# Kernel tuning notes

Hardware: AMD Instinct MI355X
Metric: run time of the kernel (lower is better)

## Reference

```python
import math, functools
import jax, jax.numpy as jnp
from jax import lax
import numpy as np

D_MODEL = 1024
BATCH = 4
SEQ = 4096
DEPTH = 4
DEC_BATCH = 8
DEC_SEQ = 64
PAST_LEN = 1024

CHUNK = 64
Q_BLOCK = 128
HEAD_DIM = 64
D_RWKV = D_MODEL // 2
N_RWKV_HEADS = D_RWKV // HEAD_DIM
LORA_DECAY = 64
LORA_ICLR = 64
N_DIFF_HEADS = D_MODEL // (4 * HEAD_DIM)
D_DIFF = N_DIFF_HEADS * 2 * HEAD_DIM
PLE_DIM = 256
NORM_EPS = 1e-6
GN_EPS = 64e-5
SUBLN_EPS = 1e-5
NEG_INF = -1e30
SHIFT_COLS = 3 * D_RWKV + LORA_DECAY + LORA_ICLR
RWKV_SIZES = (D_RWKV, D_RWKV, D_RWKV, LORA_DECAY, LORA_ICLR)
IN_SIZES = (SHIFT_COLS, D_RWKV, D_DIFF, D_DIFF, D_DIFF, D_DIFF, D_MODEL, D_MODEL)
IN_COLS = SHIFT_COLS + D_RWKV + 4 * D_DIFF + 2 * D_MODEL


def _split_points(sizes):
    return [int(s) for s in np.cumsum(sizes)[:-1]]


def rms_norm(x, g, eps=NORM_EPS):
    xf = x.astype(jnp.float32)
    y = xf * lax.rsqrt(jnp.mean(xf * xf, axis=-1, keepdims=True) + eps)
    return (y * g.astype(jnp.float32)).astype(x.dtype)


def head_group_norm(o, g, b):
    mu = jnp.mean(o, axis=-1, keepdims=True)
    var = jnp.mean(jnp.square(o - mu), axis=-1, keepdims=True)
    hn = o.shape[-2:]
    y = (o - mu) * lax.rsqrt(var + GN_EPS)
    y = y * g.astype(jnp.float32).reshape(hn) + b.astype(jnp.float32).reshape(hn)
    return y.reshape(o.shape[:-2] + (hn[0] * hn[1],))


def alibi_slopes():
    return jnp.asarray([2.0 ** (-8.0 * (h + 1) / N_DIFF_HEADS) for h in range(N_DIFF_HEADS)], dtype=jnp.float32)


def diff_attend(q, k, v, q_pos, k_pos, lam):
    s = jnp.einsum('bqhmd,bkhmd->bhmqk', q, k).astype(jnp.float32) * (HEAD_DIM ** -0.5)
    dist = jnp.abs(q_pos[:, None] - k_pos[None, :]).astype(jnp.float32)
    bias = -alibi_slopes()[:, None, None] * dist
    allowed = (k_pos[None, :] // CHUNK) <= (q_pos[:, None] // CHUNK)
    s = jnp.where(allowed, s + bias[:, None], NEG_INF)
    p = jax.nn.softmax(s, axis=-1)
    attn = p[:, :, 0] - lam * p[:, :, 1]
    return jnp.einsum('bhqk,bkhe->bqhe', attn.astype(v.dtype), v)


def prompt_attention(q, k, v, lam):
    b, t = q.shape[:2]
    nb = t // Q_BLOCK
    pos = jnp.arange(t, dtype=jnp.int32)
    qb = jnp.moveaxis(q.reshape((b, nb, Q_BLOCK) + q.shape[2:]), 1, 0)
    pb = pos.reshape(nb, Q_BLOCK)
    ob = lax.map(lambda blk: diff_attend(blk[0], k, v, blk[1], pos, lam), (qb, pb))
    return jnp.moveaxis(ob, 0, 1).reshape((b, t) + ob.shape[3:])


def sample_attention(q, k, v, lam, k_cache, v_cache):
    past, t = k_cache.shape[1], q.shape[1]
    k_all = jnp.concatenate([k_cache.astype(k.dtype), k], axis=1)
    v_all = jnp.concatenate([v_cache.astype(v.dtype), v], axis=1)
    k_pos = jnp.arange(past + t, dtype=jnp.int32)
    return diff_attend(q, k_all, v_all, k_pos[past:], k_pos, lam)


def wkv_scan(r, w, k, v, kk, a, s0):
    def step(S, inp):
        r_t, w_t, k_t, v_t, kk_t, a_t = inp
        S = (S * w_t[:, :, None, :]
             - jnp.einsum('bhvk,bhk->bhv', S, kk_t)[..., None] * (kk_t * a_t)[:, :, None, :]
             + v_t[..., :, None] * k_t[:, :, None, :])
        return S, jnp.einsum('bhvk,bhk->bhv', S, r_t)
    xs = tuple(jnp.moveaxis(u, 1, 0) for u in (r, w, k, v, kk, a))
    s_final, o = lax.scan(step, s0, xs)
    return jnp.moveaxis(o, 0, 1), s_final


def trunk_layer(x, p_emb, lp, layer_idx, shift_prev, wkv_prev, attend):
    b, t, _ = x.shape
    f32 = jnp.float32
    h = rms_norm(x, lp['norm_g'])
    z = h @ lp['w_in']
    z_shift, gate_r, q, k, v, gate_a, mg_r, mg_a = jnp.split(z, _split_points(IN_SIZES), axis=-1)

    z_prev = jnp.concatenate([shift_prev[:, None, :].astype(z.dtype), z_shift[:, :-1]], axis=1)
    zs = z_shift + (z_prev - z_shift) * lp['shift_mu']
    r_, k_, v_, wd, ad = jnp.split(zs, _split_points(RWKV_SIZES), axis=-1)
    w_log = -jax.nn.softplus(-(lp['decay_w0'] + jnp.tanh(wd) @ lp['decay_w2']).astype(f32)) - 0.5
    decay = jnp.exp(-jnp.exp(w_log))
    a = jax.nn.sigmoid((lp['iclr_a0'] + ad @ lp['iclr_a2']).astype(f32))

    def heads(u):
        return u.astype(f32).reshape(b, t, N_RWKV_HEADS, HEAD_DIM)

    kk = heads(k_ * lp['k_k'])
    kk = kk / jnp.maximum(jnp.sqrt(jnp.sum(kk * kk, axis=-1, keepdims=True)), 1e-12)
    kf = k_.astype(f32) * (1.0 + (a - 1.0) * lp['k_a'].astype(f32))
    rh, kh, vh, ah = heads(r_), heads(kf), heads(v_), heads(a)
    o_r, wkv_new = wkv_scan(rh, heads(decay), kh, vh, kk, ah, wkv_prev.astype(f32))
    bonus = jnp.sum(rh * kh * lp['r_k'].astype(f32), axis=-1, keepdims=True) * vh
    o_r = head_group_norm(o_r, lp['lnx_g'], lp['lnx_b']) + bonus.reshape(b, t, D_RWKV)
    o_r = o_r.astype(x.dtype) * jax.nn.silu(gate_r)

    qh = rms_norm(q.reshape(b, t, N_DIFF_HEADS, 2, HEAD_DIM), lp['q_norm_g'])
    kh_a = rms_norm(k.reshape(b, t, N_DIFF_HEADS, 2, HEAD_DIM), lp['k_norm_g'])
    vh_a = v.reshape(b, t, N_DIFF_HEADS, 2 * HEAD_DIM)
    lam_init = 0.8 - 0.6 * math.exp(-0.3 * layer_idx)
    lam = (jnp.exp(jnp.sum(lp['lambda_q1'].astype(f32) * lp['lambda_k1'].astype(f32)))
           - jnp.exp(jnp.sum(lp['lambda_q2'].astype(f32) * lp['lambda_k2'].astype(f32))) + lam_init)
    o_a = attend(qh, kh_a, vh_a, lam)
    o_a = rms_norm(o_a, lp['subln_g'], SUBLN_EPS) * (1.0 - lam_init)
    o_a = o_a.reshape(b, t, D_DIFF) * jax.nn.silu(gate_a)

    u = jax.nn.sigmoid(mg_r) * (o_r @ lp['w_br_r']) + jax.nn.sigmoid(mg_a) * (o_a @ lp['w_br_a'])
    x = x + u @ lp['w_out']
    e = p_emb @ lp['ple_w']
    x = x + e * jax.nn.sigmoid(rms_norm(x, lp['ple_norm_g']) @ lp['ple_gate_w'])
    return x, kh_a, vh_a, wkv_new.astype(x.dtype), z_shift[:, -1]


def setup_inputs(seed: int = 0) -> dict:
    key = jax.random.key(seed)
    ks = iter(jax.random.split(key, 48))
    f32 = jnp.float32

    def nrm(shape, scale):
        return jax.random.normal(next(ks), shape, f32) * scale

    L = DEPTH
    return {
        'x_prompt': nrm((BATCH, SEQ, D_MODEL), 1.0),
        'x_sample': nrm((DEC_BATCH, DEC_SEQ, D_MODEL), 1.0),
        'p_prompt': nrm((DEPTH, BATCH, SEQ, PLE_DIM), 1.0),
        'p_sample': nrm((DEPTH, DEC_BATCH, DEC_SEQ, PLE_DIM), 1.0),
        'cache_k': nrm((L, DEC_BATCH, PAST_LEN, N_DIFF_HEADS, 2, HEAD_DIM), 1.0),
        'cache_v': nrm((L, DEC_BATCH, PAST_LEN, N_DIFF_HEADS, 2 * HEAD_DIM), 1.0),
        'state_wkv': nrm((L, DEC_BATCH, N_RWKV_HEADS, HEAD_DIM, HEAD_DIM), 0.5),
        'state_shift': nrm((L, DEC_BATCH, SHIFT_COLS), 1.0),
        'norm_g': 1.0 + nrm((L, D_MODEL), 0.02),
        'w_in': nrm((L, D_MODEL, IN_COLS), D_MODEL ** -0.5),
        'shift_mu': jax.random.uniform(next(ks), (L, SHIFT_COLS), f32),
        'decay_w0': jax.random.uniform(next(ks), (L, D_RWKV), f32, -3.0, 0.0),
        'decay_w2': nrm((L, LORA_DECAY, D_RWKV), 0.5 * LORA_DECAY ** -0.5),
        'iclr_a0': nrm((L, D_RWKV), 0.5),
        'iclr_a2': nrm((L, LORA_ICLR, D_RWKV), 0.5 * LORA_ICLR ** -0.5),
        'k_k': 0.85 + nrm((L, D_RWKV), 0.05),
        'k_a': 1.0 + nrm((L, D_RWKV), 0.05),
        'r_k': nrm((L, N_RWKV_HEADS, HEAD_DIM), 0.1),
        'lnx_g': 1.0 + nrm((L, D_RWKV), 0.02),
        'lnx_b': nrm((L, D_RWKV), 0.02),
        'q_norm_g': 1.0 + nrm((L, HEAD_DIM), 0.02),
        'k_norm_g': 1.0 + nrm((L, HEAD_DIM), 0.02),
        'lambda_q1': nrm((L, HEAD_DIM), 0.1),
        'lambda_k1': nrm((L, HEAD_DIM), 0.1),
        'lambda_q2': nrm((L, HEAD_DIM), 0.1),
        'lambda_k2': nrm((L, HEAD_DIM), 0.1),
        'subln_g': 1.0 + nrm((L, 2 * HEAD_DIM), 0.02),
        'w_br_r': nrm((L, D_RWKV, D_MODEL), D_RWKV ** -0.5),
        'w_br_a': nrm((L, D_DIFF, D_MODEL), D_DIFF ** -0.5),
        'w_out': nrm((L, D_MODEL, D_MODEL), D_MODEL ** -0.5),
        'ple_w': nrm((L, PLE_DIM, D_MODEL), 0.5 * PLE_DIM ** -0.5),
        'ple_gate_w': nrm((L, D_MODEL, D_MODEL), D_MODEL ** -0.5),
        'ple_norm_g': 1.0 + nrm((L, D_MODEL), 0.02),
    }


def reference(x_prompt, x_sample, p_prompt, p_sample, cache_k, cache_v, state_wkv, state_shift,
              norm_g, w_in, shift_mu, decay_w0, decay_w2, iclr_a0, iclr_a2, k_k, k_a, r_k,
              lnx_g, lnx_b, q_norm_g, k_norm_g, lambda_q1, lambda_k1, lambda_q2, lambda_k2,
              subln_g, w_br_r, w_br_a, w_out, ple_w, ple_gate_w, ple_norm_g):
    y_p, y_s = x_prompt, x_sample
    kp_l, vp_l, wp_l, sp_l, ks_l, vs_l, ws_l, ss_l = [], [], [], [], [], [], [], []
    b_p = x_prompt.shape[0]
    for i in range(DEPTH):
        lp = dict(norm_g=norm_g[i], w_in=w_in[i], shift_mu=shift_mu[i], decay_w0=decay_w0[i],
                  decay_w2=decay_w2[i], iclr_a0=iclr_a0[i], iclr_a2=iclr_a2[i], k_k=k_k[i],
                  k_a=k_a[i], r_k=r_k[i], lnx_g=lnx_g[i], lnx_b=lnx_b[i], q_norm_g=q_norm_g[i],
                  k_norm_g=k_norm_g[i], lambda_q1=lambda_q1[i], lambda_k1=lambda_k1[i],
                  lambda_q2=lambda_q2[i], lambda_k2=lambda_k2[i], subln_g=subln_g[i],
                  w_br_r=w_br_r[i], w_br_a=w_br_a[i], w_out=w_out[i], ple_w=ple_w[i],
                  ple_gate_w=ple_gate_w[i], ple_norm_g=ple_norm_g[i])
        zero_shift = jnp.zeros((b_p, SHIFT_COLS), x_prompt.dtype)
        zero_wkv = jnp.zeros((b_p, N_RWKV_HEADS, HEAD_DIM, HEAD_DIM), jnp.float32)
        y_p, kp, vp, wp, sp = trunk_layer(y_p, p_prompt[i], lp, i, zero_shift, zero_wkv, prompt_attention)
        att_s = functools.partial(sample_attention, k_cache=cache_k[i], v_cache=cache_v[i])
        y_s, ks_, vs_, ws_, ss_ = trunk_layer(y_s, p_sample[i], lp, i, state_shift[i], state_wkv[i], att_s)
        kp_l.append(kp); vp_l.append(vp); wp_l.append(wp); sp_l.append(sp)
        ks_l.append(ks_); vs_l.append(vs_); ws_l.append(ws_); ss_l.append(ss_)
    return (y_p, y_s, jnp.stack(kp_l), jnp.stack(vp_l), jnp.stack(wp_l), jnp.stack(sp_l),
            jnp.stack(ks_l), jnp.stack(vs_l), jnp.stack(ws_l), jnp.stack(ss_l))
```

## Files before the change

kernel.hip:

```cpp
#include <hip/hip_runtime.h>
#include <hip/hip_cooperative_groups.h>
#include <stdint.h>
#include <stdio.h>
namespace cg = cooperative_groups;

#ifndef MEGA
#define MEGA 1
#endif

typedef unsigned short bf16_t;
typedef short bf16x8 __attribute__((ext_vector_type(8)));
typedef short s16x4 __attribute__((ext_vector_type(4)));
typedef float f32x4 __attribute__((ext_vector_type(4)));
typedef float f32x2 __attribute__((ext_vector_type(2)));
typedef float f32x16 __attribute__((ext_vector_type(16)));
typedef unsigned u32x4 __attribute__((ext_vector_type(4)));
typedef unsigned u32x2 __attribute__((ext_vector_type(2)));
typedef __bf16 bfv2 __attribute__((ext_vector_type(2)));

#define DI __device__ __forceinline__
#define XCD_BAR_WORDS 3456
DI int tid_() { int t = threadIdx.x; asm volatile("" : "+v"(t)); return t; }

constexpr int DM = 1024, MP = 16384, MS = 512, MT = 16896, NZ = 6272, NL = 4;
// ... 643 lines not shown
        for (int nk = 0; nk < 4; ++nk) acc[v2][nk] = *(const f32x4*)(sp + nk * 16 + quad * 4);
      }
#pragma unroll
      for (int nk = 0; nk < 4; ++nk) {
        u32x2 o; o[0] = pk2(acc[v2][nk][0], acc[v2][nk][1]); o[1] = pk2(acc[v2][nk][2], acc[v2][nk][3]);
        *(u32x2*)(Sb + v * 72 + nk * 16 + quad * 4) = o;
        *(u32x2*)(p.gS + (size_t)cid0 * 4096 + v * 64 + nk * 16 + quad * 4) = o;
      }
    }
    const int nmain = nch - 2;
    struct PS { bf16x8 pt[4][2]; u32x2 gv[2][4]; };
    auto ldp = [&](PS& s, int c) {
      const int cc = c < nch ? c : nch - 1;
      const size_t cid = (size_t)(cid0 + cc);
      const bf16_t* gPT = p.cPT + cid * 4096; const bf16_t* gG = p.cG + cid * 4096;
#pragma unroll
      for (int nk = 0; nk < 4; ++nk) {
#pragma unroll
        for (int ks = 0; ks < 2; ++ks) s.pt[nk][ks] = *(const bf16x8*)(gPT + (nk * 16 + l15) * 64 + ks * 32 + quad * 8);
#pragma unroll
        for (int v2 = 0; v2 < 2; ++v2) s.gv[v2][nk] = *(const u32x2*)(gG + ((wave * 2 + v2) * 16 + l15) * 64 + nk * 16 + quad * 4);
      }
    };
    auto step = [&](PS& s, int c) {
      const int buf = c & 1;
      bf16x8 sf[2][2];
      {
        const unsigned sad = lbase + (unsigned)(((buf * 64 + wave * 32 + l15) * 72 + quad * 8) * 2);
        asm volatile("ds_read_b128 %0, %4\n\tds_read_b128 %1, %4 offset:64\n\tds_read_b128 %2, %4 offset:2304\n\tds_read_b128 %3, %4 offset:2368\n\ts_waitcnt lgkmcnt(0)"
                     : "=&v"(sf[0][0]), "=&v"(sf[0][1]), "=&v"(sf[1][0]), "=&v"(sf[1][1]) : "v"(sad) : "memory");
      }
#pragma unroll
      for (int v2 = 0; v2 < 2; ++v2) {
#pragma unroll
        for (int nk = 0; nk < 4; ++nk) {
          f32x4 a = (f32x4){bf_lo(s.gv[v2][nk][0]), bf_hi(s.gv[v2][nk][0]), bf_lo(s.gv[v2][nk][1]), bf_hi(s.gv[v2][nk][1])};
#pragma unroll
          for (int ks = 0; ks < 2; ++ks) a = __builtin_amdgcn_mfma_f32_16x16x32_bf16(s.pt[nk][ks], sf[v2][ks], a, 0, 0, 0);
          acc[v2][nk] = a;
        }
      }
      ldp(s, c + 3);
      const size_t scid = (c + 1 < nch) ? (size_t)(cid0 + c + 1) : (size_t)NCH;
#pragma unroll
      for (int v2 = 0; v2 < 2; ++v2) {
        const int v = (wave * 2 + v2) * 16 + l15;
#pragma unroll
        for (int nk = 0; nk < 4; ++nk) {
          u32x2 ov; ov[0] = pk2(acc[v2][nk][0], acc[v2][nk][1]); ov[1] = pk2(acc[v2][nk][2], acc[v2][nk][3]);
          *(u32x2*)(Sb + ((buf ^ 1) * 64 + v) * 72 + nk * 16 + quad * 4) = ov;
          *(u32x2*)(p.gS + scid * 4096 + v * 64 + nk * 16 + quad * 4) = ov;
        }
      }
      asm volatile("s_waitcnt lgkmcnt(0)" ::: "memory");
    };
    PS s0, s1, s2;
    ldp(s0, 0); ldp(s1, 1); ldp(s2, 2);
#pragma unroll 1
    for (int c = 0; c < nmain; c += 3) { step(s0, c); step(s1, c + 1); step(s2, c + 2); }
    step(s0, nmain); step(s1, nmain + 1);
#pragma unroll
    for (int v2 = 0; v2 < 2; ++v2) {
      const int v = (wave * 2 + v2) * 16 + l15;
      float* so = (isp ? p.out + O_WP + (((size_t)(l * 4 + b) * 8 + h) * 64 + v) * 64 : p.out + O_WS + (((size_t)(l * 8 + b) * 8 + h) * 64 + v) * 64);
#pragma unroll
      for (int nk = 0; nk < 4; ++nk) *(f32x4*)(so + nk * 16 + quad * 4) = acc[v2][nk];
    }
  }
  __syncthreads();
}
DI void phase_o(const Params& p, int l) {
  const int tid = tid_(), wave = __builtin_amdgcn_readfirstlane(tid >> 6), lane = tid & 63, l15 = lane & 15, quad = lane >> 4;
  for (int pi = blockIdx.x; pi < NCH / 2; pi += gridDim.x) {
    const int cid = pi * 2 + (wave >> 1);
    const bool isp = cid < NCH_P;
    int bh, c;
    if (isp) { bh = cid >> 7; c = cid & 127; } else { const int j = cid - NCH_P; bh = j >> 1; c = j & 1; }
    const int b = bh >> 3, h = bh & 7;
    const int tok = (wave & 1) * 16 + l15;
    const size_t row = (size_t)((isp ? b * 4096 : MP + b * 64) + c * 32 + tok);
    bf16x8 rt[2], sa[4][2]; u32x2 oi[4], ba[4], gt[4];
#pragma unroll
    for (int ks = 0; ks < 2; ++ks) rt[ks] = *(const bf16x8*)(p.cRT + (size_t)cid * 2048 + tok * 64 + ks * 32 + quad * 8);
#pragma unroll
    for (int vt = 0; vt < 4; ++vt) {
#pragma unroll
      for (int ks = 0; ks < 2; ++ks) sa[vt][ks] = *(const bf16x8*)(p.gS + (size_t)cid * 4096 + (vt * 16 + l15) * 64 + ks * 32 + quad * 8);
      oi[vt] = *(const u32x2*)(p.cOI + (size_t)cid * 2048 + tok * 64 + vt * 16 + quad * 4);
      ba[vt] = *(const u32x2*)(p.cBA + (size_t)cid * 2048 + tok * 64 + vt * 16 + quad * 4);
      gt[vt] = *(const u32x2*)(p.z + row * NZ + C_GR + h * 64 + vt * 16 + quad * 4);
    }
    f32x4 ao[4];
#pragma unroll
    for (int vt = 0; vt < 4; ++vt) {
      f32x4 a = (f32x4){bf_lo(oi[vt][0]), bf_hi(oi[vt][0]), bf_lo(oi[vt][1]), bf_hi(oi[vt][1])};
#pragma unroll
      for (int ks = 0; ks < 2; ++ks) a = __builtin_amdgcn_mfma_f32_16x16x32_bf16(sa[vt][ks], rt[ks], a, 0, 0, 0);
      ao[vt] = a;
    }
    float sm = 0.f, sq = 0.f;
#pragma unroll
    for (int vt = 0; vt < 4; ++vt)
#pragma unroll
      for (int e = 0; e < 4; ++e) { sm += ao[vt][e]; sq += ao[vt][e] * ao[vt][e]; }
    { const float a1 = __shfl_xor(sm, 16), b1 = __shfl_xor(sq, 16); sm += a1; sq += b1; }
    { const float a1 = __shfl_xor(sm, 32), b1 = __shfl_xor(sq, 32); sm += a1; sq += b1; }
    const float mean = sm * (1.0f / 64.0f);
    const float rstd = rsqrtf(fmaxf(sq * (1.0f / 64.0f) - mean * mean, 0.f) + 64e-5f);
    const float* lg = p.lnx_g + l * 512 + h * 64;
#pragma unroll
    for (int vt = 0; vt < 4; ++vt) {
      const int vv = vt * 16 + quad * 4;
      const f32x4 g4 = *(const f32x4*)(lg + vv);
      const float y0 = ((ao[vt][0] - mean) * rstd * g4[0] + bf_lo(ba[vt][0])) * bf_lo(gt[vt][0]);
      const float y1 = ((ao[vt][1] - mean) * rstd * g4[1] + bf_hi(ba[vt][0])) * bf_hi(gt[vt][0]);
      const float y2 = ((ao[vt][2] - mean) * rstd * g4[2] + bf_lo(ba[vt][1])) * bf_lo(gt[vt][1]);
      const float y3 = ((ao[vt][3] - mean) * rstd * g4[3] + bf_hi(ba[vt][1])) * bf_hi(gt[vt][1]);
      u32x2 ov; ov[0] = pk2(y0, y1); ov[1] = pk2(y2, y3);
      *(u32x2*)(p.o_r + row * 512 + h * 64 + vv) = ov;
    }
  }
}
DI void phase_chunk(const Params& p, int l, char* lds) {
  for (int it = blockIdx.x; it < NCH; it += gridDim.x) chunk_item(p, l, it, lds);
  zero_f32(p.ss1, MT);
}

constexpr int ALD = 72;
DI void attn_item(const Params& p, int l, int item, char* lds) {
  const int tid = tid_(), wave = __builtin_amdgcn_readfirstlane(tid >> 6), lane = tid & 63;
  const int m = wave & 1, qh = wave >> 1, q = lane & 31, hh = lane >> 5;
  bf16_t* Ks = (bf16_t*)lds;
  bf16_t* Vs = Ks + 2 * 64 * ALD;
  float* xb = (float*)lds;
  bool samp; int b, h, nch, qrow0, qpos0;
  const int xq = item & 7, tk = item >> 3;
  if (tk < 4) { samp = true; const int bhs = xq + 8 * tk; b = bhs >> 2; h = bhs & 3; nch = 17; qrow0 = MP + b * 64; qpos0 = 1024; }
  else { samp = false; const int kk = tk - 4; const int qc = 63 - (kk >> 1); const int bh = xq + 8 * (kk & 1); b = bh >> 2; h = bh & 3; nch = qc + 1; qrow0 = b * 4096 + qc * 64; qpos0 = qc * 64; }
  bf16x8 qf[4];
  {
    const bf16_t* qp = p.z + (size_t)(qrow0 + qh * 32 + q) * NZ + C_Q + h * 128 + m * 64;
#pragma unroll
    for (int ks = 0; ks < 4; ++ks) qf[ks] = *(const bf16x8*)(qp + ks * 16 + hh * 8);
  }
  const float slope = exp2f(-2.0f * (float)(h + 1));
  const float LOG2E = 1.4426950408889634f;
  const float c1 = 0.125f * LOG2E, sl2 = slope * LOG2E;
  const float qposf = (float)(qpos0 + qh * 32 + q);
  f32x16 O[4];
#pragma unroll
  for (int i = 0; i < 4; ++i)
#pragma unroll
    for (int e = 0; e < 16; ++e) O[i][e] = 0.f;
  float mrun = -1e30f, lrun = 0.f;
  u32x4 rk[4], rv[4];
  auto gload = [&](int j) {
    const bf16_t* kb; size_t kld; const bf16_t* vb; size_t vld;
    if (!samp) { kb = p.z + (size_t)(b * 4096 + j * 64) * NZ + C_K + h * 128; kld = NZ; vb = p.vtp + (size_t)((b * 4 + h) * 128) * 4096 + j * 64; vld = 4096; }
    else if (j < 16) { kb = p.kc + (size_t)(b * 1024 + j * 64) * 512 + h * 128; kld = 512; vb = p.vct + (size_t)((b * 4 + h) * 128) * 1024 + j * 64; vld = 1024; }
    else { kb = p.z + (size_t)(MP + b * 64) * NZ + C_K + h * 128; kld = NZ; vb = p.vts + (size_t)((b * 4 + h) * 128) * 64; vld = 64; }
#pragma unroll
    for (int i = 0; i < 4; ++i) {
      const int c = tid + 256 * i;
      const int mm = c >> 9, key = (c >> 3) & 63, d8 = (c & 7) * 8;
      rk[i] = *(const u32x4*)(kb + (size_t)key * kld + mm * 64 + d8);
      const int vd = c >> 3, k8 = (c & 7) * 8;
      rv[i] = *(const u32x4*)(vb + (size_t)vd * vld + k8);
    }
  };
  auto sstore = [&]() {
#pragma unroll
    for (int i = 0; i < 4; ++i) {
      const int c = tid + 256 * i;
      const int mm = c >> 9, key = (c >> 3) & 63, d8 = (c & 7) * 8;
      *(u32x4*)(Ks + (mm * 64 + key) * ALD + d8) = rk[i];
      const int vd = c >> 3, k8 = (c & 7) * 8;
      *(u32x4*)(Vs + vd * ALD + k8) = rv[i];
    }
  };
  gload(0); sstore(); __syncthreads();
  for (int j = 0; j < nch; ++j) {
    if (j + 1 < nch) gload(j + 1);
    f32x16 s[2];
#pragma unroll
    for (int kt = 0; kt < 2; ++kt) {
#pragma unroll
      for (int e = 0; e < 16; ++e) s[kt][e] = 0.f;
#pragma unroll
      for (int ks = 0; ks < 4; ++ks) {
        const bf16x8 kf = *(const bf16x8*)(Ks + (m * 64 + kt * 32 + q) * ALD + ks * 16 + hh * 8);
        s[kt] = __builtin_amdgcn_mfma_f32_32x32x16_bf16(kf, qf[ks], s[kt], 0, 0, 0);
      }
    }
    float mx = -1e30f;
    const float dbase = qposf - (float)(j * 64 + 4 * hh);
#pragma unroll
    for (int kt = 0; kt < 2; ++kt)
#pragma unroll
      for (int e = 0; e < 16; ++e) {
        const float dd = dbase - (float)(kt * 32 + (e & 3) + 8 * (e >> 2));
        const float v = s[kt][e] * c1 - sl2 * fabsf(dd);
        s[kt][e] = v; mx = fmaxf(mx, v);
      }
    mx = fmaxf(mx, __shfl_xor(mx, 32));
    const float mnew = fmaxf(mrun, mx);
    const float alpha = __builtin_amdgcn_exp2f(mrun - mnew);
    const bool resc = mnew > mrun;
    mrun = mnew;
    float ps = 0.f;
#pragma unroll
    for (int kt = 0; kt < 2; ++kt)
#pragma unroll
      for (int e = 0; e < 16; ++e) { const float pe = __builtin_amdgcn_exp2f(s[kt][e] - mnew); s[kt][e] = pe; ps += pe; }
    lrun = lrun * alpha + ps;
    if (__any(resc)) {
#pragma unroll
      for (int i = 0; i < 4; ++i)
#pragma unroll
        for (int e = 0; e < 16; ++e) O[i][e] *= alpha;
    }
#pragma unroll
    for (int kt = 0; kt < 2; ++kt)
#pragma unroll
      for (int sx = 0; sx < 2; ++sx) {
        u32x4 pb;
        pb[0] = pk2(s[kt][8 * sx + 0], s[kt][8 * sx + 1]); pb[1] = pk2(s[kt][8 * sx + 2], s[kt][8 * sx + 3]);
        pb[2] = pk2(s[kt][8 * sx + 4], s[kt][8 * sx + 5]); pb[3] = pk2(s[kt][8 * sx + 6], s[kt][8 * sx + 7]);
        const bf16x8 pf = __builtin_bit_cast(bf16x8, pb);
#pragma unroll
        for (int vt = 0; vt < 4; ++vt) {
          const bf16_t* vp = Vs + (vt * 32 + q) * ALD + kt * 32 + 16 * sx + 4 * hh;
          const s16x4 lo = *(const s16x4*)vp, hi = *(const s16x4*)(vp + 8);
          const bf16x8 vf = __builtin_shufflevector(lo, hi, 0, 1, 2, 3, 4, 5, 6, 7);
          O[vt] = __builtin_amdgcn_mfma_f32_32x32x16_bf16(vf, pf, O[vt], 0, 0, 0);
        }
      }
    __syncthreads();
    if (j + 1 < nch) sstore();
    __syncthreads();
  }
  const float ltot = lrun + __shfl_xor(lrun, 32);
  const float inv = 1.0f / ltot;
#pragma unroll
  for (int i = 0; i < 4; ++i)
#pragma unroll
    for (int e = 0; e < 16; ++e) O[i][e] *= inv;
  if (m == 1) {
#pragma unroll
    for (int vt = 0; vt < 4; ++vt)
#pragma unroll
      for (int e = 0; e < 16; ++e) { const int vd = vt * 32 + (e & 3) + 8 * (e >> 2) + 4 * hh; xb[(qh * 128 + vd) * 32 + q] = O[vt][e]; }
  }
  __syncthreads();
  if (m == 0) {
    float d1 = 0.f, d2 = 0.f;
    for (int i = 0; i < 64; ++i) { d1 += p.lq1[l * 64 + i] * p.lk1[l * 64 + i]; d2 += p.lq2[l * 64 + i] * p.lk2[l * 64 + i]; }
    const float lam_init = 0.8f - 0.6f * __expf(-0.3f * (float)l);
    const float lam = __expf(d1) - __expf(d2) + lam_init;
    float ss = 0.f;
#pragma unroll
    for (int vt = 0; vt < 4; ++vt)
#pragma unroll
      for (int e = 0; e < 16; ++e) {
        const int vd = vt * 32 + (e & 3) + 8 * (e >> 2) + 4 * hh;
        const float o2 = xb[(qh * 128 + vd) * 32 + q];
        const float o = O[vt][e] - lam * o2; O[vt][e] = o; ss += o * o;
      }
    ss += __shfl_xor(ss, 32);
    const float rstd = rsqrtf(ss * (1.0f / 128.0f) + 1e-5f) * (1.0f - lam_init);
    const size_t row = (size_t)(qrow0 + qh * 32 + q);
    const float* sg = p.subln_g + l * 128;
#pragma unroll
    for (int vt = 0; vt < 4; ++vt)
#pragma unroll
      for (int e4 = 0; e4 < 4; ++e4) {
        const int vd = vt * 32 + 8 * e4 + 4 * hh;
        const u32x2 gu = *(const u32x2*)(p.z + row * NZ + C_GA + h * 128 + vd);
        const f32x4 gv = *(const f32x4*)(sg + vd);
        const float y0 = O[vt][4 * e4 + 0] * rstd * gv[0] * bf_lo(gu[0]);
        const float y1 = O[vt][4 * e4 + 1] * rstd * gv[1] * bf_hi(gu[0]);
        const float y2 = O[vt][4 * e4 + 2] * rstd * gv[2] * bf_lo(gu[1]);
        const float y3 = O[vt][4 * e4 + 3] * rstd * gv[3] * bf_hi(gu[1]);
        u32x2 ov; ov[0] = pk2(y0, y1); ov[1] = pk2(y2, y3);
        *(u32x2*)(p.o_a + row * 512 + h * 128 + vd) = ov;
      }
  }
  __syncthreads();
}

DI void phase_mix(const Params& p, int l, char* lds) {
  __shared__ int s_next;
  if (blockIdx.x < 96) rec_item(p, l, blockIdx.x, lds);
  unsigned* ctr = p.bar + XCD_BAR_WORDS + 64 * l + (blockIdx.x & 7);
  for (;;) {
    __syncthreads();
    if (threadIdx.x == 0) { const int k = (int)atomicAdd(ctr, 1u); s_next = k < 132 ? k * 8 + (int)(blockIdx.x & 7) : 1 << 20; }
    __syncthreads();
    const int it = s_next;
    if (it >= (1 << 20)) break;
    attn_item(p, l, it, lds);
  }
}

DI void phase_merge(const Params& p, int l, char* lds) {
  const int tid = tid_(), wave = __builtin_amdgcn_readfirstlane(tid >> 6), lane = tid & 63;
  const int wm = wave >> 1, wn = wave & 1, l15 = lane & 15, quad = lane >> 4;
  for (int r = 0;; ++r) {
    const int g = xcd_tile(r, 132 * 8); if (g < 0) break;
    int mt, nt; tile_decode(g, 132, 8, mt, nt);
    f32x4 a1[4][4]; zero_acc(a1);
    gemm_dma(a1, p.o_r + (size_t)mt * 128 * 512, 512, p.wt_brr + (size_t)nt * 128 * 512, 512, 512, lds);
    u32x2 pk[4][4];
#pragma unroll
    for (int mi = 0; mi < 4; ++mi) {
      const int R = mt * 128 + wm * 64 + mi * 16 + l15;
#pragma unroll
      for (int ni = 0; ni < 4; ++ni) {
        const int c = nt * 128 + wn * 64 + ni * 16 + quad * 4;
        const u32x2 g1 = *(const u32x2*)(p.z + (size_t)R * NZ + C_MR + c);
        const f32x4 v1 = a1[mi][ni];
        pk[mi][ni][0] = pk2(bf_lo(g1[0]) * v1[0], bf_hi(g1[0]) * v1[1]);
        pk[mi][ni][1] = pk2(bf_lo(g1[1]) * v1[2], bf_hi(g1[1]) * v1[3]);
      }
    }
    zero_acc(a1);
    gemm_dma(a1, p.o_a + (size_t)mt * 128 * 512, 512, p.wt_bra + (size_t)nt * 128 * 512, 512, 512, lds);
#pragma unroll
    for (int mi = 0; mi < 4; ++mi) {
      const int R = mt * 128 + wm * 64 + mi * 16 + l15;
#pragma unroll
      for (int ni = 0; ni < 4; ++ni) {
        const int c = nt * 128 + wn * 64 + ni * 16 + quad * 4;
        const u32x2 g2 = *(const u32x2*)(p.z + (size_t)R * NZ + C_MA + c);
        const f32x4 v2 = a1[mi][ni]; const u32x2 u1 = pk[mi][ni];
        u32x2 o;
        o[0] = pk2(bf_lo(u1[0]) + bf_lo(g2[0]) * v2[0], bf_hi(u1[0]) + bf_hi(g2[0]) * v2[1]);
        o[1] = pk2(bf_lo(u1[1]) + bf_lo(g2[1]) * v2[2], bf_hi(u1[1]) + bf_hi(g2[1]) * v2[3]);
        *(u32x2*)(p.hn + (size_t)R * DM + c) = o;
      }
    }
  }
}
DI void phase_out(const Params& p, int l, char* lds) {
  const int tid = tid_(), wave = __builtin_amdgcn_readfirstlane(tid >> 6), lane = tid & 63;
  const int wm = wave >> 1, wn = wave & 1, l15 = lane & 15, quad = lane >> 4;
  for (int r = 0;; ++r) {
    const int g = xcd_tile(r, 132 * 8); if (g < 0) break;
    int mt, nt; tile_decode(g, 132, 8, mt, nt);
    f32x4 acc[4][4]; zero_acc(acc);
    gemm_dma(acc, p.hn + (size_t)mt * 128 * DM, DM, p.wt_out + (size_t)nt * 128 * DM, DM, DM, lds);
#pragma unroll
    for (int mi = 0; mi < 4; ++mi) {
      const int R = mt * 128 + wm * 64 + mi * 16 + l15;
      const float* xr = x_row(p, l, R);
      const float* g2 = p.ple_norm_g + l * DM;
      bf16_t* xb = p.o_r + (size_t)R * DM;
      float sq = 0.f;
#pragma unroll
      for (int ni = 0; ni < 4; ++ni) {
        const int c = nt * 128 + wn * 64 + ni * 16 + quad * 4;
        const f32x4 xv = *(const f32x4*)(xr + c);
        const f32x4 x1 = xv + acc[mi][ni];
        *(f32x4*)(p.out + (size_t)R * DM + c) = x1;
        const f32x4 gv = *(const f32x4*)(g2 + c);
        u32x2 o; o[0] = pk2(x1[0] * gv[0], x1[1] * gv[1]); o[1] = pk2(x1[2] * gv[2], x1[3] * gv[3]);
        *(u32x2*)(xb + c) = o;
        sq += x1[0] * x1[0] + x1[1] * x1[1] + x1[2] * x1[2] + x1[3] * x1[3];
      }
      sq += __shfl_xor(sq, 16); sq += __shfl_xor(sq, 32);
      if (quad == 0) atomicAdd(p.ss2 + R, sq);
    }
  }
}
DI void phase_ple(const Params& p, int l, char* lds) {
  const int tid = tid_(), wave = __builtin_amdgcn_readfirstlane(tid >> 6), lane = tid & 63;
  const int wm = wave >> 1, wn = wave & 1, l15 = lane & 15, quad = lane >> 4;
  for (int r = 0;; ++r) {
    const int g = xcd_tile(r, 132 * 8); if (g < 0) break;
    int mt, nt; tile_decode(g, 132, 8, mt, nt);
    f32x4 a1[4][4]; zero_acc(a1);
    gemm_dma(a1, p.o_r + (size_t)mt * 128 * DM, DM, p.wt_gate + (size_t)nt * 128 * DM, DM, DM, lds);
    u32x2 pk[4][4];
#pragma unroll
    for (int mi = 0; mi < 4; ++mi) {
      const float rs = rsqrtf(p.ss2[mt * 128 + wm * 64 + mi * 16 + l15] * (1.0f / 1024.0f) + 1e-6f);
#pragma unroll
      for (int ni = 0; ni < 4; ++ni) { const f32x4 v = a1[mi][ni] * rs; pk[mi][ni][0] = pk2(sigmoidf_(v[0]), sigmoidf_(v[1])); pk[mi][ni][1] = pk2(sigmoidf_(v[2]), sigmoidf_(v[3])); }
    }
    zero_acc(a1);
    const int r0 = mt * 128;
    const float* pa = r0 < MP ? p.pp + ((size_t)l * MP + r0) * 256 : p.ps + ((size_t)l * MS + (r0 - MP)) * 256;
    gemm_core<true>(a1, pa, 256, p.wt_ple + (size_t)nt * 128 * 256, 256, 256, lds);
#pragma unroll
    for (int mi = 0; mi < 4; ++mi) {
      const int R = mt * 128 + wm * 64 + mi * 16 + l15;
      float sq = 0.f;
#pragma unroll
      for (int ni = 0; ni < 4; ++ni) {
        const int c = nt * 128 + wn * 64 + ni * 16 + quad * 4;
        float* xo = p.out + (size_t)R * DM + c;
        const f32x4 xv = *(const f32x4*)xo; const f32x4 e = a1[mi][ni]; const u32x2 g = pk[mi][ni];
        f32x4 o;
        o[0] = xv[0] + e[0] * bf_lo(g[0]); o[1] = xv[1] + e[1] * bf_hi(g[0]);
        o[2] = xv[2] + e[2] * bf_lo(g[1]); o[3] = xv[3] + e[3] * bf_hi(g[1]);
        *(f32x4*)xo = o;
        if (l + 1 < NL) {
          const f32x4 gn = *(const f32x4*)(p.norm_g + (l + 1) * DM + c);
          u32x2 hv; hv[0] = pk2(o[0] * gn[0], o[1] * gn[1]); hv[1] = pk2(o[2] * gn[2], o[3] * gn[3]);
          *(u32x2*)(p.hn + (size_t)R * DM + c) = hv;
          sq += o[0] * o[0] + o[1] * o[1] + o[2] * o[2] + o[3] * o[3];
        }
      }
      if (l + 1 < NL) {
        sq += __shfl_xor(sq, 16); sq += __shfl_xor(sq, 32);
        if (quad == 0) atomicAdd(p.ss1 + R, sq);
      }
    }
  }
  if (l + 1 < NL) {
    for (int it = blockIdx.x; it < 2080 + 16 + 2048; it += gridDim.x) {
      if (it < 2080) wconv_tile(p, l + 1, it, (float*)lds);
      else if (it < 2096) wconv_tile(p, l + 1, 2400 + (it - 2080), (float*)lds);
      else cache_item(p, l + 1, it - 2096, lds);
    }
  }
}


#define XB_TMO      128
#define XB_XCNT(j)  (256  + 64 * (j))
#define XB_XSUB(j)  (1280 + 64 * (j))
#define XB_XGEN(j)  (2304 + 64 * (j))
#define XB_TOP      3328
#define XB_TOPGEN   3392
#define XB_SPIN_CAP (1u << 18)
#define LAS __attribute__((address_space(3)))
DI unsigned xb_ld(unsigned* p)              { return __hip_atomic_load(p, __ATOMIC_RELAXED, __HIP_MEMORY_SCOPE_AGENT); }
DI unsigned xb_add(unsigned* p, unsigned v) { return __hip_atomic_fetch_add(p, v, __ATOMIC_RELAXED, __HIP_MEMORY_SCOPE_AGENT); }
DI unsigned xb_xcc_id() { return (unsigned)__builtin_amdgcn_s_getreg((3 << 11) | 20) & 0xFu; }
#define XB_SPIN(cond, bar) do { unsigned _sp = 0; while (cond) { __builtin_amdgcn_s_sleep(1); \
    if ((++_sp & 255u) == 0u) { if (xb_ld(&(bar)[XB_TMO])) break; if (_sp > XB_SPIN_CAP) { atomicAdd(&(bar)[XB_TMO], 1u); break; } } } } while (0)
struct XcdBarrier { unsigned* bar; unsigned x; volatile LAS unsigned* st; };
DI XcdBarrier xcd_barrier_post(unsigned* bar, volatile LAS unsigned* st) {
  XcdBarrier b; b.bar = bar; b.x = xb_xcc_id(); b.st = st;
  if (threadIdx.x == 0) (void)xb_add(&bar[XB_XCNT(b.x)], 1u);
  return b;
}
DI void xcd_barrier_complete(unsigned* bar, unsigned x, unsigned& nloc, unsigned& nx) {
  const unsigned G = gridDim.x * gridDim.y * gridDim.z;
  unsigned sum, cnt, mine, sp = 0u;
  for (;;) {
    sum = 0u; cnt = 0u; mine = 0u;
#pragma unroll
    for (unsigned j = 0; j < 16; ++j) { const unsigned c = xb_ld(&bar[XB_XCNT(j)]); sum += c; cnt += (c > 0u) ? 1u : 0u; mine = (j == x) ? c : mine; }
    if (sum == G) break;
    __builtin_amdgcn_s_sleep(1);
    if ((++sp & 255u) == 0u) { if (xb_ld(&bar[XB_TMO])) break; if (sp > XB_SPIN_CAP) { atomicAdd(&bar[XB_TMO], 1u); break; } }
  }
  nloc = mine > 0u ? mine : 1u; nx = cnt > 0u ? cnt : 1u;
}
DI void xcd_barrier(const XcdBarrier& b) {
  asm volatile("s_waitcnt vmcnt(0)" ::: "memory");
  __syncthreads();
  if (threadIdx.x == 0) {
    unsigned* bar = b.bar;
    __builtin_amdgcn_s_waitcnt(0);
    unsigned nloc = b.st[0], nx = b.st[1];
    if (nloc == 0u) { xcd_barrier_complete(bar, b.x, nloc, nx); b.st[0] = nloc; b.st[1] = nx; }
    const unsigned old = xb_add(&bar[XB_XSUB(b.x)], 1u);
    const unsigned gen = old / nloc;
    if (old + 1u == (gen + 1u) * nloc) {
      __builtin_amdgcn_fence(__ATOMIC_RELEASE, "agent");
      asm volatile("s_waitcnt vmcnt(0)" ::: "memory");
      const unsigned og = xb_add(&bar[XB_TOP], 1u);
      const unsigned tg = og / nx;
      if (og + 1u == (tg + 1u) * nx) xb_add(&bar[XB_TOPGEN], 1u);
      else XB_SPIN(xb_ld(&bar[XB_TOPGEN]) == tg, bar);
      __builtin_amdgcn_fence(__ATOMIC_ACQUIRE, "agent");
      xb_add(&bar[XB_XGEN(b.x)], 1u);
      asm volatile("s_waitcnt vmcnt(0)" ::: "memory");
    } else {
      XB_SPIN(xb_ld(&bar[XB_XGEN(b.x)]) == gen, bar);
      __builtin_amdgcn_fence(__ATOMIC_ACQUIRE, "agent");
      asm volatile("s_waitcnt vmcnt(0)" ::: "memory");
    }
  }
  __syncthreads();
}
constexpr int LDS_BYTES = 73728;
DI void run_phase(const Params& p, int ph, int l, char* lds) {
  switch (ph) {
    case 1: phase_norm0(p, lds); break;
    case 2: phase_gemm_in(p, l, lds); break;
    case 3: phase_mix(p, l, lds); break;
    case 4: phase_merge(p, l, lds); break;
    case 5: phase_out(p, l, lds); break;
    case 6: break;
    case 7: phase_ple(p, l, lds); break;
    case 8: phase_chunk(p, l, lds); break;
  }
}

#if MEGA
__global__ void __launch_bounds__(256, 2) k_mega(Params p) {
  __shared__ __attribute__((aligned(16))) char lds[LDS_BYTES];
  __shared__ uint4 xb_words;
  cg::grid_group grid = cg::this_grid();
  if (threadIdx.x == 0) xb_words = make_uint4(0u, 0u, 0u, 0u);
  __syncthreads();
  const XcdBarrier xb = xcd_barrier_post(p.bar, (volatile LAS unsigned*)&xb_words);
  phase_norm0(p, lds);
  grid.sync();
#pragma unroll 1
  for (int l = 0; l < NL; ++l) {
    phase_gemm_in(p, l, lds); xcd_barrier(xb);
    phase_chunk(p, l, lds); xcd_barrier(xb);
    phase_mix(p, l, lds); xcd_barrier(xb);
    phase_o(p, l); xcd_barrier(xb);
    phase_merge(p, l, lds); xcd_barrier(xb);
    phase_out(p, l, lds); xcd_barrier(xb);
    phase_ple(p, l, lds); if (l + 1 < NL) xcd_barrier(xb);
  }
}
#else
template <int PH>
__global__ void __launch_bounds__(256, 2) k_phase(Params p, int l) {
  __shared__ __attribute__((aligned(16))) char lds[LDS_BYTES];
  run_phase(p, PH, l, lds);
}
#endif

extern "C" void kernel_launch(void* const* d_in, const int* in_sizes, int n_in, void* d_out, int out_size, void* d_ws, size_t ws_size,
                              hipStream_t stream) {
  Params p{};
  const float** pf = (const float**)&p;
  for (int i = 0; i < 33; ++i) pf[i] = (const float*)d_in[i];
  p.out = (float*)d_out;
  char* w = (char*)d_ws; size_t off = 0;
  auto take = [&](size_t bytes) { char* r = w + off; off += (bytes + 255) & ~(size_t)255; return (bf16_t*)r; };
  p.gS = take((size_t)(NCH + 1) * 4096 * 2);
  p.ss1 = (float*)take((size_t)MT * 4); p.ss2 = (float*)take((size_t)MT * 4);
  p.bar = (unsigned*)take((size_t)(XCD_BAR_WORDS + 64 * NL) * 4);
  p.wt_in = take((size_t)NZ * 1024 * 2);
  p.wt_brr = take((size_t)1024 * 512 * 2);
  p.wt_bra = take((size_t)1024 * 512 * 2);
  p.wt_out = take((size_t)1024 * 1024 * 2);
  p.wt_ple = take((size_t)1024 * 256 * 2);
  p.wt_gate = take((size_t)1024 * 1024 * 2);
  p.w2t = take((size_t)512 * 64 * 2);
  p.a2t = take((size_t)512 * 64 * 2);
  p.z = take((size_t)MT * NZ * 2);
  p.vtp = take((size_t)16 * 128 * 4096 * 2);
  p.vts = take((size_t)32 * 128 * 64 * 2);
  p.kc = take((size_t)8 * 1024 * 512 * 2);
  p.vct = take((size_t)32 * 128 * 1024 * 2);
  p.o_r = take((size_t)MT * 512 * 2);
  p.o_a = take((size_t)MT * 512 * 2);
  p.hn = take((size_t)MT * DM * 2);
  p.cPT = p.hn;
  p.cG = take((size_t)NCH * 4096 * 2);
  p.cRT = take((size_t)NCH * 2048 * 2);
  p.cOI = take((size_t)NCH * 2048 * 2);
  p.cBA = take((size_t)NCH * 2048 * 2);
  if (off > ws_size) { fprintf(stderr, "workspace too small: need %zu have %zu\n", off, ws_size); return; }
#if MEGA
  hipMemsetAsync(p.bar, 0, (size_t)(XCD_BAR_WORDS + 64 * NL) * 4, stream);
  static int grid_blocks = 0;
  if (!grid_blocks) {
    int dev = 0, cus = 0, per_cu = 0;
    hipGetDevice(&dev);
    hipDeviceGetAttribute(&cus, hipDeviceAttributeMultiprocessorCount, dev);
    hipOccupancyMaxActiveBlocksPerMultiprocessor(&per_cu, k_mega, 256, 0);
    if (per_cu > 2) per_cu = 2;
    grid_blocks = cus * per_cu;
  }
  void* args[] = {&p};
  hipError_t e = hipLaunchCooperativeKernel((void*)k_mega, dim3(grid_blocks), dim3(256), args, 0, stream);
  if (e != hipSuccess) fprintf(stderr, "cooperative launch failed: %s (grid %d)\n", hipGetErrorString(e), grid_blocks);
#else
  const int G = 512;
  for (int l = 0; l < NL; ++l) {
    k_phase<1><<<G, 256, 0, stream>>>(p, l);
    k_phase<2><<<G, 256, 0, stream>>>(p, l);
    k_phase<8><<<G, 256, 0, stream>>>(p, l);
    k_phase<3><<<G, 256, 0, stream>>>(p, l);
    k_phase<4><<<G, 256, 0, stream>>>(p, l);
    k_phase<5><<<G, 256, 0, stream>>>(p, l);
    k_phase<6><<<G, 256, 0, stream>>>(p, l);
    k_phase<7><<<G, 256, 0, stream>>>(p, l);
  }
#endif
}
```

Baseline: 4.401 ms.

## Split decode rows off into small split-K 32x32 GEMM tiles for tail balancing

The merge, output and PLE GEMM phases now run 128-row tiles only over the prompt rows (128 M-tiles instead of 132). The 512 sample rows are handled by a new set of 512 small 32x32 tiles that split K across four waves and reduce through LDS. This is meant to remove the tail-wave imbalance where 1056 large tiles do not divide evenly over the grid. In exchange, the small tiles read operands straight from global memory without LDS staging and add two block barriers per reduction.

```diff
diff --git a/kernel.hip b/kernel.hip
--- a/kernel.hip
+++ b/kernel.hip
@@ -969,12 +969,116 @@
   }
 }
 
+template <bool A_F32>
+DI void mini_gemm(f32x4 (&acc)[2][2], const void* Ap, int lda, const bf16_t* Bp, int ldb, int K, int wave, int l15, int quad) {
+  const int kw = K >> 2, k0 = wave * kw;
+#pragma unroll 2
+  for (int ks = 0; ks < kw; ks += 32) {
+    bf16x8 a[2], b[2];
+#pragma unroll
+    for (int mi = 0; mi < 2; ++mi) {
+      if (A_F32) {
+        const float* ap = (const float*)Ap + (size_t)(mi * 16 + l15) * lda + k0 + ks + quad * 8;
+        const f32x4 v0 = *(const f32x4*)ap, v1 = *(const f32x4*)(ap + 4);
+        u32x4 t; t[0] = pk2(v0[0], v0[1]); t[1] = pk2(v0[2], v0[3]); t[2] = pk2(v1[0], v1[1]); t[3] = pk2(v1[2], v1[3]);
+        a[mi] = __builtin_bit_cast(bf16x8, t);
+      } else {
+        a[mi] = *(const bf16x8*)((const bf16_t*)Ap + (size_t)(mi * 16 + l15) * lda + k0 + ks + quad * 8);
+      }
+      b[mi] = *(const bf16x8*)(Bp + (size_t)(mi * 16 + l15) * ldb + k0 + ks + quad * 8);
+    }
+#pragma unroll
+    for (int mi = 0; mi < 2; ++mi)
+#pragma unroll
+      for (int ni = 0; ni < 2; ++ni) acc[mi][ni] = __builtin_amdgcn_mfma_f32_16x16x32_bf16(b[ni], a[mi], acc[mi][ni], 0, 0, 0);
+  }
+}
+DI f32x4 mini_reduce(const f32x4 (&acc)[2][2], char* lds, int wave, int lane) {
+  float* red = (float*)lds;
+  __syncthreads();
+#pragma unroll
+  for (int i = 0; i < 2; ++i)
+#pragma unroll
+    for (int j = 0; j < 2; ++j)
+#pragma unroll
+      for (int e = 0; e < 4; ++e) red[((wave * 4 + i * 2 + j) * 4 + e) * 64 + lane] = acc[i][j][e];
+  __syncthreads();
+  f32x4 r;
+#pragma unroll
+  for (int e = 0; e < 4; ++e) r[e] = (red[((0 * 4 + wave) * 4 + e) * 64 + lane] + red[((1 * 4 + wave) * 4 + e) * 64 + lane]) + (red[((2 * 4 + wave) * 4 + e) * 64 + lane] + red[((3 * 4 + wave) * 4 + e) * 64 + lane]);
+  return r;
+}
+DI void zero_mini(f32x4 (&acc)[2][2]) {
+#pragma unroll
+  for (int i = 0; i < 2; ++i)
+#pragma unroll
+    for (int j = 0; j < 2; ++j) acc[i][j] = (f32x4){0.f, 0.f, 0.f, 0.f};
+}
+DI void mini_merge(const Params& p, int l, int t, char* lds) {
+  const int tid = tid_(), wave = __builtin_amdgcn_readfirstlane(tid >> 6), lane = tid & 63, l15 = lane & 15, quad = lane >> 4;
+  const int R0 = MP + (t >> 5) * 32, C0 = (t & 31) * 32;
+  f32x4 acc[2][2]; zero_mini(acc);
+  mini_gemm<false>(acc, p.o_r + (size_t)R0 * 512, 512, p.wt_brr + (size_t)C0 * 512, 512, 512, wave, l15, quad);
+  const f32x4 v1 = mini_reduce(acc, lds, wave, lane);
+  zero_mini(acc);
+  mini_gemm<false>(acc, p.o_a + (size_t)R0 * 512, 512, p.wt_bra + (size_t)C0 * 512, 512, 512, wave, l15, quad);
+  const f32x4 v2 = mini_reduce(acc, lds, wave, lane);
+  const int R = R0 + (wave >> 1) * 16 + l15, c = C0 + (wave & 1) * 16 + quad * 4;
+  const u32x2 g1 = *(const u32x2*)(p.z + (size_t)R * NZ + C_MR + c), g2 = *(const u32x2*)(p.z + (size_t)R * NZ + C_MA + c);
+  u32x2 o;
+  o[0] = pk2(bf_lo(g1[0]) * v1[0] + bf_lo(g2[0]) * v2[0], bf_hi(g1[0]) * v1[1] + bf_hi(g2[0]) * v2[1]);
+  o[1] = pk2(bf_lo(g1[1]) * v1[2] + bf_lo(g2[1]) * v2[2], bf_hi(g1[1]) * v1[3] + bf_hi(g2[1]) * v2[3]);
+  *(u32x2*)(p.hn + (size_t)R * DM + c) = o;
+}
+DI void mini_out(const Params& p, int l, int t, char* lds) {
+  const int tid = tid_(), wave = __builtin_amdgcn_readfirstlane(tid >> 6), lane = tid & 63, l15 = lane & 15, quad = lane >> 4;
+  const int R0 = MP + (t >> 5) * 32, C0 = (t & 31) * 32;
+  f32x4 acc[2][2]; zero_mini(acc);
+  mini_gemm<false>(acc, p.hn + (size_t)R0 * DM, DM, p.wt_out + (size_t)C0 * DM, DM, DM, wave, l15, quad);
+  const f32x4 v = mini_reduce(acc, lds, wave, lane);
+  const int R = R0 + (wave >> 1) * 16 + l15, c = C0 + (wave & 1) * 16 + quad * 4;
+  const f32x4 xv = *(const f32x4*)(x_row(p, l, R) + c);
+  const f32x4 x1 = xv + v;
+  *(f32x4*)(p.out + (size_t)R * DM + c) = x1;
+  const f32x4 gv = *(const f32x4*)(p.ple_norm_g + l * DM + c);
+  u32x2 o; o[0] = pk2(x1[0] * gv[0], x1[1] * gv[1]); o[1] = pk2(x1[2] * gv[2], x1[3] * gv[3]);
+  *(u32x2*)(p.o_r + (size_t)R * DM + c) = o;
+  float sq = x1[0] * x1[0] + x1[1] * x1[1] + x1[2] * x1[2] + x1[3] * x1[3];
+  sq += __shfl_xor(sq, 16); sq += __shfl_xor(sq, 32);
+  if (quad == 0) atomicAdd(p.ss2 + R, sq);
+}
+DI void mini_ple(const Params& p, int l, int t, char* lds) {
+  const int tid = tid_(), wave = __builtin_amdgcn_readfirstlane(tid >> 6), lane = tid & 63, l15 = lane & 15, quad = lane >> 4;
+  const int R0 = MP + (t >> 5) * 32, C0 = (t & 31) * 32;
+  f32x4 acc[2][2]; zero_mini(acc);
+  mini_gemm<false>(acc, p.o_r + (size_t)R0 * DM, DM, p.wt_gate + (size_t)C0 * DM, DM, DM, wave, l15, quad);
+  const f32x4 g = mini_reduce(acc, lds, wave, lane);
+  zero_mini(acc);
+  mini_gemm<true>(acc, p.ps + ((size_t)l * MS + (R0 - MP)) * 256, 256, p.wt_ple + (size_t)C0 * 256, 256, 256, wave, l15, quad);
+  const f32x4 e = mini_reduce(acc, lds, wave, lane);
+  const int R = R0 + (wave >> 1) * 16 + l15, c = C0 + (wave & 1) * 16 + quad * 4;
+  const float rs = rsqrtf(p.ss2[R] * (1.0f / 1024.0f) + 1e-6f);
+  float* xo = p.out + (size_t)R * DM + c;
+  const f32x4 xv = *(const f32x4*)xo;
+  f32x4 o;
+#pragma unroll
+  for (int k = 0; k < 4; ++k) o[k] = xv[k] + e[k] * bf1((bf16_t)(pk2(sigmoidf_(g[k] * rs), 0.f) & 0xffff));
+  *(f32x4*)xo = o;
+  if (l + 1 < NL) {
+    const f32x4 gn = *(const f32x4*)(p.norm_g + (l + 1) * DM + c);
+    u32x2 hv; hv[0] = pk2(o[0] * gn[0], o[1] * gn[1]); hv[1] = pk2(o[2] * gn[2], o[3] * gn[3]);
+    *(u32x2*)(p.hn + (size_t)R * DM + c) = hv;
+    float sq = o[0] * o[0] + o[1] * o[1] + o[2] * o[2] + o[3] * o[3];
+    sq += __shfl_xor(sq, 16); sq += __shfl_xor(sq, 32);
+    if (quad == 0) atomicAdd(p.ss1 + R, sq);
+  }
+}
 DI void phase_merge(const Params& p, int l, char* lds) {
   const int tid = tid_(), wave = __builtin_amdgcn_readfirstlane(tid >> 6), lane = tid & 63;
   const int wm = wave >> 1, wn = wave & 1, l15 = lane & 15, quad = lane >> 4;
   for (int r = 0;; ++r) {
-    const int g = xcd_tile(r, 132 * 8); if (g < 0) break;
-    int mt, nt; tile_decode(g, 132, 8, mt, nt);
+    const int g = xcd_tile(r, 128 * 8); if (g < 0) break;
+    int mt, nt; tile_decode(g, 128, 8, mt, nt);
     f32x4 a1[4][4]; zero_acc(a1);
     gemm_dma(a1, p.o_r + (size_t)mt * 128 * 512, 512, p.wt_brr + (size_t)nt * 128 * 512, 512, 512, lds);
     u32x2 pk[4][4];
@@ -1007,13 +1111,14 @@
       }
     }
   }
+  for (int t = blockIdx.x; t < 512; t += gridDim.x) mini_merge(p, l, t, lds);
 }
 DI void phase_out(const Params& p, int l, char* lds) {
   const int tid = tid_(), wave = __builtin_amdgcn_readfirstlane(tid >> 6), lane = tid & 63;
   const int wm = wave >> 1, wn = wave & 1, l15 = lane & 15, quad = lane >> 4;
   for (int r = 0;; ++r) {
-    const int g = xcd_tile(r, 132 * 8); if (g < 0) break;
-    int mt, nt; tile_decode(g, 132, 8, mt, nt);
+    const int g = xcd_tile(r, 128 * 8); if (g < 0) break;
+    int mt, nt; tile_decode(g, 128, 8, mt, nt);
     f32x4 acc[4][4]; zero_acc(acc);
     gemm_dma(acc, p.hn + (size_t)mt * 128 * DM, DM, p.wt_out + (size_t)nt * 128 * DM, DM, DM, lds);
 #pragma unroll
@@ -1038,13 +1143,14 @@
       if (quad == 0) atomicAdd(p.ss2 + R, sq);
     }
   }
+  for (int t = blockIdx.x; t < 512; t += gridDim.x) mini_out(p, l, t, lds);
 }
 DI void phase_ple(const Params& p, int l, char* lds) {
   const int tid = tid_(), wave = __builtin_amdgcn_readfirstlane(tid >> 6), lane = tid & 63;
   const int wm = wave >> 1, wn = wave & 1, l15 = lane & 15, quad = lane >> 4;
   for (int r = 0;; ++r) {
-    const int g = xcd_tile(r, 132 * 8); if (g < 0) break;
-    int mt, nt; tile_decode(g, 132, 8, mt, nt);
+    const int g = xcd_tile(r, 128 * 8); if (g < 0) break;
+    int mt, nt; tile_decode(g, 128, 8, mt, nt);
     f32x4 a1[4][4]; zero_acc(a1);
     gemm_dma(a1, p.o_r + (size_t)mt * 128 * DM, DM, p.wt_gate + (size_t)nt * 128 * DM, DM, DM, lds);
     u32x2 pk[4][4];
@@ -1084,6 +1190,7 @@
       }
     }
   }
+  for (int t = blockIdx.x; t < 512; t += gridDim.x) mini_ple(p, l, t, lds);
   if (l + 1 < NL) {
     for (int it = blockIdx.x; it < 2080 + 16 + 2048; it += gridDim.x) {
       if (it < 2080) wconv_tile(p, l + 1, it, (float*)lds);
```

Result: no change. 4.322 ms (-1.8%).
